# Performance work log

Measured on AMD Instinct MI355X. Metric: run time of the kernel, lower is better.

Reference implementation:

```python
import math
import jax, jax.numpy as jnp
from jax import lax
import numpy as np

D_MODEL = 1024
BATCH = 8
SEQ = 8192
DEPTH = 1

GRID_W = 64
CTX_LEN = 256
DA_HEADS = 8
DA_DH = 64
DA_DV = 2 * DA_DH
Q_BLOCK = 128
GLA_HEADS = 4
GLA_DK = D_MODEL // (2 * GLA_HEADS)
GLA_DV = D_MODEL // GLA_HEADS
GLA_GATE_RANK = 16
GLA_GATE_NORM = 16.0
GLA_CHUNK = 64
D_FF = 4 * D_MODEL
ROPE_THETA = 10000.0
ROPE_AXIS_DIM = DA_DH // 2
N_BRANCH = 2
N_MOD = 6
EPS = 1e-6
IN_WIDTHS = (DA_HEADS * 2 * DA_DH,
             DA_HEADS * 2 * DA_DH,
             DA_HEADS * DA_DV,
             GLA_HEADS * GLA_DK,
             GLA_HEADS * GLA_DK,
             GLA_HEADS * GLA_DV,
             2 * GLA_GATE_RANK,
             GLA_HEADS * GLA_DV,
             N_BRANCH * D_MODEL)
D_IN = sum(IN_WIDTHS)


def rms_norm(x, gain):
    xf = x.astype(jnp.float32)
    y = xf * lax.rsqrt(jnp.mean(xf * xf, axis=-1, keepdims=True) + EPS)
    return (y * gain.astype(jnp.float32)).astype(x.dtype)


def modulate(x, shift, scale):
    return x * (1.0 + scale) + shift


def axial_angles(T):
    rows = T // GRID_W
    r, col = jnp.meshgrid(jnp.arange(rows), jnp.arange(GRID_W), indexing='ij')
    inv = ROPE_THETA ** (-jnp.arange(0, ROPE_AXIS_DIM, 2, dtype=jnp.float32) / ROPE_AXIS_DIM)
    ang_r = r.reshape(-1, 1).astype(jnp.float32) * inv
    ang_c = col.reshape(-1, 1).astype(jnp.float32) * inv
    return ang_r, ang_c


def rotate_half_pairs(x, ang):
    cos = jnp.cos(ang)[:, None, None, :].astype(x.dtype)
    sin = jnp.sin(ang)[:, None, None, :].astype(x.dtype)
    x1, x2 = jnp.split(x, 2, axis=-1)
    return jnp.concatenate([x1 * cos - x2 * sin, x2 * cos + x1 * sin], axis=-1)


def axial_rope(x, ang_r, ang_c):
    return jnp.concatenate([rotate_half_pairs(x[..., :ROPE_AXIS_DIM], ang_r),
                            rotate_half_pairs(x[..., ROPE_AXIS_DIM:], ang_c)], axis=-1)


def diff_attend(q, k, v, lam):
    B, Tq = q.shape[:2]
    nblk = Tq // Q_BLOCK
    qb = q.reshape(B, nblk, Q_BLOCK, DA_HEADS, 2, DA_DH).swapaxes(0, 1)
    scale = DA_DH ** -0.5

    def block(qi):
        s = jnp.einsum('bqhcd,bkhcd->bhcqk', qi, k).astype(jnp.float32) * scale
        p = jax.nn.softmax(s, axis=-1)
        p = p[:, :, 0] - lam * p[:, :, 1]
        return jnp.einsum('bhqk,bkhe->bqhe', p.astype(v.dtype), v)

    o = lax.map(block, qb)
    return o.swapaxes(0, 1).reshape(B, Tq, DA_HEADS, DA_DV)


def gla_chunk_scan(q, k, v, g, state):
    B, H, T, _ = q.shape
    dv = v.shape[-1]
    n = T // GLA_CHUNK

    def chunks(a):
        return jnp.moveaxis(a.astype(jnp.float32).reshape(B, H, n, GLA_CHUNK, a.shape[-1]), 2, 0)

    tri = jnp.tril(jnp.ones((GLA_CHUNK, GLA_CHUNK), dtype=bool))[:, :, None]

    def step(S, inp):
        qc, kc, vc, gc = inp
        b = jnp.cumsum(gc, axis=2)
        o_inter = jnp.einsum('bhik,bhkv->bhiv', qc * jnp.exp(b), S)
        diff = b[:, :, :, None, :] - b[:, :, None, :, :]
        decay = jnp.where(tri, jnp.exp(jnp.where(tri, diff, 0.0)), 0.0)
        A = jnp.einsum('bhik,bhjk,bhijk->bhij', qc, kc, decay)
        o_intra = jnp.einsum('bhij,bhjv->bhiv', A, vc)
        b_last = b[:, :, -1:]
        S = jnp.exp(b_last)[:, :, 0, :, None] * S + jnp.einsum(
            'bhjk,bhjv->bhkv', kc * jnp.exp(b_last - b), vc)
        return S, o_inter + o_intra

    S, o = lax.scan(step, state.astype(jnp.float32), (chunks(q), chunks(k), chunks(v), chunks(g)))
    return jnp.moveaxis(o, 0, 2).reshape(B, H, T, dv), S


def gla_final_state(k, v, g):
    b = jnp.cumsum(g.astype(jnp.float32), axis=2)
    w = jnp.exp(b[:, :, -1:] - b)
    return jnp.einsum('bhtk,bhtv->bhkv', k.astype(jnp.float32) * w, v.astype(jnp.float32))


def flip_t(a):
    return jnp.flip(a, axis=2)


def gla_bidir(q, k, v, g_f, g_b, S_f, S_b):
    o_f, _ = gla_chunk_scan(q, k, v, g_f, S_f)
    o_b, _ = gla_chunk_scan(flip_t(q), flip_t(k), flip_t(v), flip_t(g_b), S_b)
    return o_f + flip_t(o_b)


def project(h, w_in, w_gate_up, b_gate_up):
    B, T = h.shape[:2]
    parts = jnp.split(h @ w_in, np.cumsum(IN_WIDTHS)[:-1].tolist(), axis=-1)
    da_q, da_k, da_v, gq, gk, gv, g_low, g_out, merge = parts
    da_q = da_q.reshape(B, T, DA_HEADS, 2, DA_DH)
    da_k = da_k.reshape(B, T, DA_HEADS, 2, DA_DH)
    da_v = da_v.reshape(B, T, DA_HEADS, DA_DV)

    def heads(a, d):
        return a.reshape(B, T, GLA_HEADS, d).transpose(0, 2, 1, 3)

    gq = heads(gq, GLA_DK) * (GLA_DK ** -0.5)
    gk = heads(gk, GLA_DK)
    gv = heads(gv, GLA_DV)
    gate = jnp.einsum('btzr,zrk->btzk', g_low.reshape(B, T, 2, GLA_GATE_RANK), w_gate_up) + b_gate_up
    gate = jax.nn.log_sigmoid(gate.astype(jnp.float32)) / GLA_GATE_NORM
    g_f = heads(gate[:, :, 0], GLA_DK)
    g_b = heads(gate[:, :, 1], GLA_DK)
    return da_q, da_k, da_v, gq, gk, gv, g_f, g_b, g_out, merge


def finish_and_merge(o_da, o_gla, g_out, merge, p, lam_init):
    B, T = o_da.shape[:2]
    y_da = (rms_norm(o_da, p['da_head_norm']) * (1.0 - lam_init)).reshape(B, T, DA_HEADS * DA_DV)
    o_gla = jnp.swapaxes(o_gla, 1, 2).astype(g_out.dtype)
    y_gla = (rms_norm(o_gla, p['gla_head_norm'])
             * jax.nn.silu(g_out.reshape(B, T, GLA_HEADS, GLA_DV))).reshape(B, T, GLA_HEADS * GLA_DV)
    gates = jax.nn.sigmoid(merge).reshape(B, T, N_BRANCH, D_MODEL)
    y = gates[:, :, 0] * (y_da @ p['w_branch_da']) + gates[:, :, 1] * (y_gla @ p['w_branch_gla'])
    return y @ p['w_out']


def sq_relu_mlp(h, w_ff1, w_ff2):
    return jnp.square(jax.nn.relu(h @ w_ff1)) @ w_ff2


def trunk_layer(x, ctx, mod_lat, mod_ctx, p, layer_idx, update_ctx):
    T = x.shape[1]
    lam_init = 0.8 - 0.6 * math.exp(-0.3 * layer_idx)
    f32 = jnp.float32
    lam = (jnp.exp(jnp.sum(p['lambda_q1'].astype(f32) * p['lambda_k1'].astype(f32)))
           - jnp.exp(jnp.sum(p['lambda_q2'].astype(f32) * p['lambda_k2'].astype(f32))) + lam_init)
    sh1, sc1, gt1, sh2, sc2, gt2 = jnp.split(mod_lat, N_MOD, axis=-1)
    csh1, csc1, cgt1, csh2, csc2, cgt2 = jnp.split(mod_ctx, N_MOD, axis=-1)

    h = modulate(rms_norm(x, p['pre_norm1']), sh1, sc1)
    hc = modulate(rms_norm(ctx, p['pre_norm1']), csh1, csc1)
    da_q, da_k, da_v, gq, gk, gv, g_f, g_b, g_out, merge = project(h, p['w_in'], p['w_gate_up'], p['b_gate_up'])
    cda_q, cda_k, cda_v, cgq, cgk, cgv, cg_f, cg_b, cg_out, cmerge = project(hc, p['w_in'], p['w_gate_up'], p['b_gate_up'])

    ang_r, ang_c = axial_angles(T)
    q_lat = axial_rope(da_q, ang_r, ang_c)
    k_lat = axial_rope(da_k, ang_r, ang_c)
    k_all = jnp.concatenate([k_lat, cda_k], axis=1)
    v_all = jnp.concatenate([da_v, cda_v], axis=1)
    o_da = diff_attend(q_lat, k_all, v_all, lam)

    S_f = gla_final_state(cgk, cgv, cg_f)
    S_b = gla_final_state(flip_t(cgk), flip_t(cgv), flip_t(cg_b))
    o_gla = gla_bidir(gq, gk, gv, g_f, g_b, S_f, S_b)

    y = finish_and_merge(o_da, o_gla, g_out, merge, p, lam_init)
    x_new = x + gt1 * rms_norm(y, p['post_norm1'])

    h2 = modulate(rms_norm(x_new, p['pre_norm2']), sh2, sc2)
    x_new = x_new + gt2 * rms_norm(sq_relu_mlp(h2, p['w_ff1'], p['w_ff2']), p['post_norm2'])

    if update_ctx:
        o_da_c = diff_attend(cda_q, cda_k, cda_v, lam)
        zero_state = jnp.zeros_like(S_f)
        o_gla_c = gla_bidir(cgq, cgk, cgv, cg_f, cg_b, zero_state, zero_state)
        yc = finish_and_merge(o_da_c, o_gla_c, cg_out, cmerge, p, lam_init)
        ctx = ctx + cgt1 * rms_norm(yc, p['post_norm1'])
        hc2 = modulate(rms_norm(ctx, p['pre_norm2']), csh2, csc2)
        ctx = ctx + cgt2 * rms_norm(sq_relu_mlp(hc2, p['w_ff1'], p['w_ff2']), p['post_norm2'])
    return x_new, ctx


def setup_inputs(seed: int = 0) -> dict:
    key = jax.random.key(seed)
    ks = jax.random.split(key, 26)
    D = D_MODEL
    nrm = jax.random.normal
    f32 = jnp.float32

    def gain(k, d):
        return 1.0 + 0.05 * nrm(k, (DEPTH, d), f32)

    return {
        'x': nrm(ks[0], (BATCH, SEQ, D), f32),
        'c': nrm(ks[1], (BATCH, D), f32),
        'ctx': nrm(ks[2], (BATCH, CTX_LEN, D), f32),
        'c_ctx': nrm(ks[3], (D,), f32),
        'w_mod': nrm(ks[4], (DEPTH, D, N_MOD * D), f32) * (0.5 * D ** -0.5),
        'b_mod': 0.01 * nrm(ks[5], (DEPTH, N_MOD * D), f32),
        'pre_norm1': gain(ks[6], D),
        'w_in': nrm(ks[7], (DEPTH, D, D_IN), f32) * D ** -0.5,
        'w_gate_up': nrm(ks[8], (DEPTH, 2, GLA_GATE_RANK, GLA_HEADS * GLA_DK), f32) * GLA_GATE_RANK ** -0.5,
        'b_gate_up': 0.1 * nrm(ks[9], (DEPTH, 2, GLA_HEADS * GLA_DK), f32),
        'lambda_q1': 0.1 * nrm(ks[10], (DEPTH, DA_DH), f32),
        'lambda_k1': 0.1 * nrm(ks[11], (DEPTH, DA_DH), f32),
        'lambda_q2': 0.1 * nrm(ks[12], (DEPTH, DA_DH), f32),
        'lambda_k2': 0.1 * nrm(ks[13], (DEPTH, DA_DH), f32),
        'da_head_norm': gain(ks[14], DA_DV),
        'gla_head_norm': gain(ks[15], GLA_DV),
        'w_branch_da': nrm(ks[16], (DEPTH, DA_HEADS * DA_DV, D), f32) * (DA_HEADS * DA_DV) ** -0.5,
        'w_branch_gla': nrm(ks[17], (DEPTH, GLA_HEADS * GLA_DV, D), f32) * (GLA_HEADS * GLA_DV) ** -0.5,
        'w_out': nrm(ks[18], (DEPTH, D, D), f32) * D ** -0.5,
        'post_norm1': gain(ks[19], D),
        'pre_norm2': gain(ks[20], D),
        'w_ff1': nrm(ks[21], (DEPTH, D, D_FF), f32) * D ** -0.5,
        'w_ff2': nrm(ks[22], (DEPTH, D_FF, D), f32) * D_FF ** -0.5,
        'post_norm2': gain(ks[23], D),
    }


def reference(x, c, ctx, c_ctx, w_mod, b_mod, pre_norm1, w_in, w_gate_up, b_gate_up,
              lambda_q1, lambda_k1, lambda_q2, lambda_k2, da_head_norm, gla_head_norm,
              w_branch_da, w_branch_gla, w_out, post_norm1, pre_norm2, w_ff1, w_ff2, post_norm2):
    for layer in range(DEPTH):
        mod_lat = (jax.nn.silu(c) @ w_mod[layer] + b_mod[layer])[:, None, :]
        mod_ctx = (jax.nn.silu(c_ctx) @ w_mod[layer] + b_mod[layer])[None, None, :]
        p = {
            'pre_norm1': pre_norm1[layer], 'w_in': w_in[layer],
            'w_gate_up': w_gate_up[layer], 'b_gate_up': b_gate_up[layer],
            'lambda_q1': lambda_q1[layer], 'lambda_k1': lambda_k1[layer],
            'lambda_q2': lambda_q2[layer], 'lambda_k2': lambda_k2[layer],
            'da_head_norm': da_head_norm[layer], 'gla_head_norm': gla_head_norm[layer],
            'w_branch_da': w_branch_da[layer], 'w_branch_gla': w_branch_gla[layer],
            'w_out': w_out[layer], 'post_norm1': post_norm1[layer],
            'pre_norm2': pre_norm2[layer], 'w_ff1': w_ff1[layer], 'w_ff2': w_ff2[layer],
            'post_norm2': post_norm2[layer],
        }
        x, ctx = trunk_layer(x, ctx, mod_lat, mod_ctx, p, layer, layer + 1 < DEPTH)
    return x
```

## Files before the change

kernel.hip:

```cpp
#include <hip/hip_runtime.h>
#include <hip/hip_cooperative_groups.h>
#include <cstdio>
namespace cg = cooperative_groups;

typedef unsigned short bf16_t;
typedef short bf16x8 __attribute__((ext_vector_type(8)));
typedef float f32x16 __attribute__((ext_vector_type(16)));
typedef float f32x4 __attribute__((ext_vector_type(4)));
typedef float f32x2 __attribute__((ext_vector_type(2)));
typedef __bf16 bf2_t __attribute__((ext_vector_type(2)));
typedef _Float16 h4_t __attribute__((ext_vector_type(4)));

#define DI __device__ __forceinline__
#define MFMA32(a, b, c) __builtin_amdgcn_mfma_f32_32x32x16_bf16((a), (b), (c), 0, 0, 0)

constexpr int NT = 512;
constexpr int TLAT = 8192, NB = 8, NLAT = 65536, NROW = 67584, TKV = 8448;
constexpr float EPS = 1e-6f;
constexpr size_t MiB = 1048576;
constexpr size_t OFF_WIN = 0;
constexpr size_t OFF_WDA = OFF_WIN + 8448ull * 1024 * 2;
constexpr size_t OFF_WGLA = OFF_WDA + 2 * MiB;
constexpr size_t OFF_WOUT = OFF_WGLA + 2 * MiB;
constexpr size_t OFF_WFF1 = OFF_WOUT + 2 * MiB;
// ... 266 lines not shown
    return fmaxf(__uint_as_float(r[0]), __uint_as_float(r[1]));
}
DI float xhalf_sum(float v) {
    typedef unsigned u32x2 __attribute__((ext_vector_type(2)));
    const unsigned u = __float_as_uint(v);
    const u32x2 r = __builtin_amdgcn_permlane32_swap(u, u, false, false);
    return __uint_as_float(r[0]) + __uint_as_float(r[1]);
}
template <class Epi>
DI void gemm_panel(const bf16_t* A, int lda, const bf16_t* B, int ldb, int K, int panel, int NTl, char* smem, Epi& epi) {
    for (int nt = 0; nt < NTl; ++nt)
        gemm_tile<false>(A, lda, B, ldb, K, panel * 256, nt * 256, nt == 0, nt + 1 < NTl, panel * 256, (nt + 1) * 256, smem, epi);
}

DI float quad_sum(float v) { v += __shfl_xor(v, 16); v += __shfl_xor(v, 32); return v; }
struct EpiIn {
    bf16_t *Q, *Kk, *Vt, *gq, *gk, *gvT, *sg, *mg; float* glow; const float* rope; float* kmax;
    static DI bool is_vt(int nt) { return (nt >= 8 && nt < 12) || (nt >= 16 && nt < 20); }
    DI void vt(int row0, int col, const f32x4& v) const {
        int b, t;
        if (row0 < NLAT) { b = row0 >> 13; t = row0 & 8191; } else { const int r2 = row0 - NLAT; b = r2 >> 8; t = TLAT + (r2 & 255); }
        bf16_t* dst;
        if (col < 3072) { const int c = col - 2048; dst = Vt + (size_t)((b * 8 + (c >> 7)) * 128 + (c & 127)) * TKV + t; }
        else { const int c = col - 4096; dst = gvT + (size_t)((b * 4 + (c >> 8)) * 256 + (c & 255)) * TKV + t; }
        uint2 u; u.x = pk2(v[0], v[1]); u.y = pk2(v[2], v[3]);
        *(uint2*)dst = u;
    }
    DI void operator()(int row, int cb, const f32x4 (&v)[4], int q) const {
        if (cb >= 8224) return;
        const bool lat = row < NLAT;
        int b, t;
        if (lat) { b = row >> 13; t = row & 8191; } else { const int r2 = row - NLAT; b = r2 >> 8; t = TLAT + (r2 & 255); }
        if (cb < 2048) {
            const bool isq = cb < 1024;
            if (isq && !lat) return;
            const int c = cb & 1023, head = c >> 7, comp = (c >> 6) & 1;
            f32x4 o[4];
            if (lat) {
#pragma unroll
                for (int half = 0; half < 2; ++half) {
                    const int pos = half ? (t & 63) : (t >> 6);
                    const f32x4 c4 = *(const f32x4*)(rope + pos * 16 + 4 * q), s4 = *(const f32x4*)(rope + 2048 + pos * 16 + 4 * q);
#pragma unroll
                    for (int j = 0; j < 4; ++j) {
                        const float x1 = v[2 * half][j], x2 = v[2 * half + 1][j];
                        o[2 * half][j] = x1 * c4[j] - x2 * s4[j];
                        o[2 * half + 1][j] = x2 * c4[j] + x1 * s4[j];
                    }
                }
            } else {
#pragma unroll
                for (int ni = 0; ni < 4; ++ni) o[ni] = v[ni];
            }
            if (!isq) {
#pragma unroll
                for (int half = 0; half < 2; ++half) {
                    float ssq = 0.f;
#pragma unroll
                    for (int j = 0; j < 4; ++j) ssq += o[2 * half][j] * o[2 * half][j] + o[2 * half + 1][j] * o[2 * half + 1][j];
                    ssq = quad_sum(ssq);
#pragma unroll
                    for (int of = 8; of >= 1; of >>= 1) ssq = fmaxf(ssq, __shfl_xor(ssq, of));
                    if ((threadIdx.x & 63) == 0) atomicMax((unsigned*)(kmax + ((b * 8 + head) * 2 + comp) * 2 + half), __float_as_uint(ssq));
                }
            }
            const float scl = isq ? 0.125f * 1.4426950408889634f : 1.0f;
            bf16_t* dst = isq ? Q + ((size_t)((b * 8 + head) * 2 + comp) * TLAT + t) * 64 : Kk + ((size_t)((b * 8 + head) * 2 + comp) * TKV + t) * 64;
#pragma unroll
            for (int ni = 0; ni < 4; ++ni) {
                uint2 u; u.x = pk2(o[ni][0] * scl, o[ni][1] * scl); u.y = pk2(o[ni][2] * scl, o[ni][3] * scl);
                *(uint2*)(dst + 16 * ni + 4 * q) = u;
            }
        } else if (cb < 3072) {
        } else if (cb < 4096) {
            const bool isq = cb < 3584;
            if (isq && !lat) return;
            const int c = (cb - 3072) & 511;
            const float scl = isq ? 0.08838834764831845f : 1.0f;
            bf16_t* dst = (isq ? gq : gk) + (size_t)row * 512 + c;
#pragma unroll
            for (int ni = 0; ni < 4; ++ni) {
                uint2 u; u.x = pk2(v[ni][0] * scl, v[ni][1] * scl); u.y = pk2(v[ni][2] * scl, v[ni][3] * scl);
                *(uint2*)(dst + 16 * ni + 4 * q) = u;
            }
        } else if (cb < 5120) {
        } else if (cb < 6144) {
            if (!lat) return;
            bf16_t* dst = sg + (size_t)row * 1024 + (cb - 5120);
#pragma unroll
            for (int ni = 0; ni < 4; ++ni) {
                float s[4];
#pragma unroll
                for (int j = 0; j < 4; ++j) { const float xx = v[ni][j]; s[j] = xx * sigmoidf_(xx); }
                uint2 u; u.x = pk2(s[0], s[1]); u.y = pk2(s[2], s[3]);
                *(uint2*)(dst + 16 * ni + 4 * q) = u;
            }
        } else if (cb < 8192) {
            if (!lat) return;
            bf16_t* dst = mg + (size_t)row * 2048 + (cb - 6144);
#pragma unroll
            for (int ni = 0; ni < 4; ++ni) {
                uint2 u; u.x = pk2(sigmoidf_(v[ni][0]), sigmoidf_(v[ni][1])); u.y = pk2(sigmoidf_(v[ni][2]), sigmoidf_(v[ni][3]));
                *(uint2*)(dst + 16 * ni + 4 * q) = u;
            }
        } else {
            float* dst = glow + (size_t)row * 32;
#pragma unroll
            for (int ni = 0; ni < 2; ++ni) *(f32x4*)(dst + 16 * ni + 4 * q) = v[ni];
        }
    }
};

struct EpiGate0 {
    bf16_t* mg;
    DI void operator()(int row, int cb, const f32x4 (&v)[4], int q) const {
#pragma unroll
        for (int ni = 0; ni < 4; ++ni) {
            const int col = cb + 16 * ni + 4 * q;
            const uint2 m = *(const uint2*)(mg + (size_t)row * 2048 + col);
            uint2 u; u.x = pk2(v[ni][0] * bflo(m.x), v[ni][1] * bfhi(m.x)); u.y = pk2(v[ni][2] * bflo(m.y), v[ni][3] * bfhi(m.y));
            *(uint2*)(mg + (size_t)row * 2048 + col) = u;
        }
    }
};
struct EpiGate1 {
    bf16_t* Y; const bf16_t* mg;
    DI void operator()(int row, int cb, const f32x4 (&v)[4], int q) const {
#pragma unroll
        for (int ni = 0; ni < 4; ++ni) {
            const int col = cb + 16 * ni + 4 * q;
            const uint2 m = *(const uint2*)(mg + (size_t)row * 2048 + 1024 + col);
            const uint2 pr = *(const uint2*)(mg + (size_t)row * 2048 + col);
            uint2 u; u.x = pk2(bflo(pr.x) + v[ni][0] * bflo(m.x), bfhi(pr.x) + v[ni][1] * bfhi(m.x));
            u.y = pk2(bflo(pr.y) + v[ni][2] * bflo(m.y), bfhi(pr.y) + v[ni][3] * bfhi(m.y));
            *(uint2*)(Y + (size_t)row * 1024 + col) = u;
        }
    }
};
template <int ACT>
struct EpiStore {
    bf16_t* O; int ldo;
    DI void operator()(int row, int cb, const f32x4 (&v)[4], int q) const {
#pragma unroll
        for (int ni = 0; ni < 4; ++ni) {
            float s[4];
#pragma unroll
            for (int j = 0; j < 4; ++j) { float xx = v[ni][j]; if (ACT == 1) { xx = fmaxf(xx, 0.f); xx = xx * xx; } s[j] = xx; }
            uint2 u; u.x = pk2(s[0], s[1]); u.y = pk2(s[2], s[3]);
            *(uint2*)(O + (size_t)row * ldo + cb + 16 * ni + 4 * q) = u;
        }
    }
};

DI int kappa(int r) { return (r & ~12) | ((r & 4) << 1) | ((r & 8) >> 1); }

DI float max16(const f32x16& s) {
    const float a = fmaxf(fmaxf(fmaxf(s[0], s[1]), fmaxf(s[2], s[3])), fmaxf(fmaxf(s[4], s[5]), fmaxf(s[6], s[7])));
    const float b = fmaxf(fmaxf(fmaxf(s[8], s[9]), fmaxf(s[10], s[11])), fmaxf(fmaxf(s[12], s[13]), fmaxf(s[14], s[15])));
    return fmaxf(a, b);
}

template <bool FAST>
DI void attn_kloop(char* smem, char* sdst, const bf16_t* gk0, const bf16_t* gk1, const bf16_t* gv, int comp, int krow, int ksw, int vsw, int l31, int hh,
                   const bf16x8 (&qf)[4], f32x16 (&O)[4], float& m, float& l) {
#define ATT_STAGE(buf, kt_) do { _Pragma("unroll") for (int jj = 0; jj < 2; ++jj) { \
            GLDS16(gk0 + (size_t)((kt_) * 128 + 64 * jj) * 64, sdst + (buf) * 65536 + jj * 8192); \
            GLDS16(gk1 + (size_t)((kt_) * 128 + 64 * jj) * 64, sdst + (buf) * 65536 + 16384 + jj * 8192); } \
            _Pragma("unroll") for (int jj = 0; jj < 4; ++jj) GLDS16(gv + (size_t)(32 * jj) * TKV + (kt_) * 128, sdst + (buf) * 65536 + 32768 + jj * 8192); } while (0)
    ATT_STAGE(0, 0);
    asm volatile("s_waitcnt vmcnt(0)" ::: "memory");
    __syncthreads();
    f32x16 sinit;
#pragma unroll
    for (int e = 0; e < 16; ++e) sinit[e] = FAST ? -m : 0.f;
    constexpr int NKT = TKV / 128;
    for (int kt = 0; kt < NKT; ++kt) {
        const int cur = kt & 1;
        if (kt + 1 < NKT) ATT_STAGE(cur ^ 1, kt + 1);
        const char* sb = smem + cur * 65536;
        const char* skc = sb + comp * 16384;
        if (FAST) {
            bf16x8 kf[4];
#pragma unroll
            for (int ks = 0; ks < 4; ++ks) kf[ks] = *(const bf16x8*)(skc + krow * 128 + (((2 * ks + hh) ^ ksw) << 4));
            f32x16 Sn = MFMA32(kf[0], qf[0], sinit);
            Sn = MFMA32(kf[1], qf[1], Sn); Sn = MFMA32(kf[2], qf[2], Sn); Sn = MFMA32(kf[3], qf[3], Sn);
#pragma unroll
            for (int sub = 0; sub < 4; ++sub) {
                const f32x16 Sc = Sn;
                bf16x8 va[4], vb[4];
#pragma unroll
                for (int dt = 0; dt < 4; ++dt) va[dt] = *(const bf16x8*)(sb + 32768 + (32 * dt + l31) * 256 + (((4 * sub + hh) ^ vsw) << 4));
                if (sub < 3) {
#pragma unroll
                    for (int ks = 0; ks < 4; ++ks) kf[ks] = *(const bf16x8*)(skc + (32 * (sub + 1) + krow) * 128 + (((2 * ks + hh) ^ ksw) << 4));
                }
                __builtin_amdgcn_sched_barrier(0);
                float pv[16];
#pragma unroll
                for (int e = 0; e < 16; ++e) { pv[e] = __builtin_amdgcn_exp2f(Sc[e]); l += pv[e]; }
                typedef unsigned u32x4 __attribute__((ext_vector_type(4)));
                const u32x4 ua = {pk2(pv[0], pv[1]), pk2(pv[2], pv[3]), pk2(pv[4], pv[5]), pk2(pv[6], pv[7])};
                const u32x4 ub = {pk2(pv[8], pv[9]), pk2(pv[10], pv[11]), pk2(pv[12], pv[13]), pk2(pv[14], pv[15])};
                const bf16x8 pb0 = __builtin_bit_cast(bf16x8, ua), pb1 = __builtin_bit_cast(bf16x8, ub);
#pragma unroll
                for (int dt = 0; dt < 4; ++dt) vb[dt] = *(const bf16x8*)(sb + 32768 + (32 * dt + l31) * 256 + (((4 * sub + 2 + hh) ^ vsw) << 4));
                __builtin_amdgcn_sched_barrier(0);
                if (sub < 3) {
                    O[0] = MFMA32(va[0], pb0, O[0]); Sn = MFMA32(kf[0], qf[0], sinit);
                    O[1] = MFMA32(va[1], pb0, O[1]); Sn = MFMA32(kf[1], qf[1], Sn);
                    O[2] = MFMA32(va[2], pb0, O[2]); Sn = MFMA32(kf[2], qf[2], Sn);
                    O[3] = MFMA32(va[3], pb0, O[3]); Sn = MFMA32(kf[3], qf[3], Sn);
                } else {
                    O[0] = MFMA32(va[0], pb0, O[0]); O[1] = MFMA32(va[1], pb0, O[1]); O[2] = MFMA32(va[2], pb0, O[2]); O[3] = MFMA32(va[3], pb0, O[3]);
                }
                O[0] = MFMA32(vb[0], pb1, O[0]); O[1] = MFMA32(vb[1], pb1, O[1]); O[2] = MFMA32(vb[2], pb1, O[2]); O[3] = MFMA32(vb[3], pb1, O[3]);
            }
        } else {
        f32x16 S[4];
#pragma unroll
        for (int sub = 0; sub < 4; ++sub) {
#pragma unroll
            for (int ks = 0; ks < 4; ++ks) {
                const bf16x8 kf = *(const bf16x8*)(skc + (32 * sub + krow) * 128 + (((2 * ks + hh) ^ ksw) << 4));
                S[sub] = MFMA32(kf, qf[ks], ks == 0 ? sinit : S[sub]);
            }
        }
        {
            float mt = fmaxf(fmaxf(max16(S[0]), max16(S[1])), fmaxf(max16(S[2]), max16(S[3])));
            mt = xhalf_max(mt);
            if (__any(mt > m + 8.0f)) {
                const float mn = fmaxf(m, mt);
                const float al = __builtin_amdgcn_exp2f(m - mn);
                l *= al;
#pragma unroll
                for (int d = 0; d < 4; ++d)
#pragma unroll
                    for (int e = 0; e < 16; ++e) O[d][e] *= al;
                m = mn;
            }
        }
#pragma unroll
        for (int sub = 0; sub < 4; ++sub) {
            float pv[16];
#pragma unroll
            for (int e = 0; e < 16; ++e) { pv[e] = __builtin_amdgcn_exp2f(S[sub][e] - m); l += pv[e]; }
            typedef unsigned u32x4 __attribute__((ext_vector_type(4)));
            const u32x4 ua = {pk2(pv[0], pv[1]), pk2(pv[2], pv[3]), pk2(pv[4], pv[5]), pk2(pv[6], pv[7])};
            const u32x4 ub = {pk2(pv[8], pv[9]), pk2(pv[10], pv[11]), pk2(pv[12], pv[13]), pk2(pv[14], pv[15])};
            const bf16x8 pb0 = __builtin_bit_cast(bf16x8, ua), pb1 = __builtin_bit_cast(bf16x8, ub);
#pragma unroll
            for (int dt = 0; dt < 4; ++dt) {
                const char* vr = sb + 32768 + (32 * dt + l31) * 256;
                const bf16x8 v0 = *(const bf16x8*)(vr + (((4 * sub + hh) ^ vsw) << 4));
                const bf16x8 v1 = *(const bf16x8*)(vr + (((4 * sub + 2 + hh) ^ vsw) << 4));
                O[dt] = MFMA32(v0, pb0, O[dt]);
                O[dt] = MFMA32(v1, pb1, O[dt]);
            }
        }
        }
        asm volatile("s_waitcnt vmcnt(0)" ::: "memory");
        __syncthreads();
    }
#undef ATT_STAGE
}

DI void phase_attn(const Params& p, char* smem) {
    const int tid = get_tid(), lane = tid & 63, w = tid >> 6, l31 = lane & 31, hh = lane >> 5;
    const int g = w >> 1, comp = w & 1;
    const bf16_t* Q = (const bf16_t*)(p.ws + R_Q);
    const bf16_t* Kk = (const bf16_t*)(p.ws + R_K);
    const bf16_t* Vt = (const bf16_t*)(p.ws + R_VT);
    const float* kmax = (const float*)(p.ws + OFF_KMAX);
    bf16_t* YDA = (bf16_t*)(p.ws + R_H);
    float d1 = 0.f, d2 = 0.f;
    for (int i = 0; i < 64; ++i) { d1 += p.lq1[i] * p.lk1[i]; d2 += p.lq2[i] * p.lk2[i]; }
    const float lam = __expf(d1) - __expf(d2) + 0.2f;
    const int krs = 8 * w + (lane >> 3), kcs = (lane & 7) ^ (4 * (w & 1) + (lane >> 4));
    const int vrs = 4 * w + (lane >> 4), vcs = (lane & 15) ^ ((4 * w + (lane >> 4)) & 15);
    const int krow = kappa(l31);
    const int ksw = (krow >> 1) & 7, vsw = l31 & 15;
    float* xbuf = (float*)smem + g * 4096;
    char* sdst = smem + w * 1024;
    for (int id = blockIdx.x; id < 4096; id += gridDim.x) {
        const int x = id & 7, j = id >> 3, bh = (j >> 6) * 8 + x, qt = j & 63;
        const int b = bh >> 3, h = bh & 7;
        const bf16_t* qp = Q + ((size_t)(bh * 2 + comp) * TLAT + qt * 128 + g * 32 + l31) * 64 + hh * 8;
        bf16x8 qf[4];
#pragma unroll
        for (int ks = 0; ks < 4; ++ks) qf[ks] = *(const bf16x8*)(qp + ks * 16);
        float qn = 0.f;
#pragma unroll
        for (int ks = 0; ks < 4; ++ks)
#pragma unroll
            for (int e = 0; e < 8; ++e) { const float qv = __uint_as_float(((unsigned)(unsigned short)qf[ks][e]) << 16); qn += qv * qv; }
        qn = xhalf_sum(qn);
        const float kb = sqrtf(kmax[(bh * 2 + comp) * 2] + kmax[(bh * 2 + comp) * 2 + 1]);
        const float mb = sqrtf(qn) * kb * 1.01f + 1e-3f;
        const bf16_t* gk0 = Kk + ((size_t)(bh * 2 + 0) * TKV + krs) * 64 + kcs * 8;
        const bf16_t* gk1 = gk0 + (size_t)TKV * 64;
        const bf16_t* gv = Vt + ((size_t)bh * 128 + vrs) * TKV + vcs * 8;
        f32x16 O[4];
#pragma unroll
        for (int d = 0; d < 4; ++d)
#pragma unroll
            for (int e = 0; e < 16; ++e) O[d][e] = 0.f;
        float m, l = 0.f;
        const int slow = __syncthreads_or(!(mb <= 60.0f));
        if (!slow) { m = mb; attn_kloop<true>(smem, sdst, gk0, gk1, gv, comp, krow, ksw, vsw, l31, hh, qf, O, m, l); }
        else { m = -INFINITY; attn_kloop<false>(smem, sdst, gk0, gk1, gv, comp, krow, ksw, vsw, l31, hh, qf, O, m, l); }
        l = xhalf_sum(l);
        if (comp == 1) {
            const float i1 = lam / l;
#pragma unroll
            for (int d = 0; d < 4; ++d)
#pragma unroll
                for (int e = 0; e < 16; ++e) xbuf[(d * 16 + e) * 64 + lane] = O[d][e] * i1;
        }
        __syncthreads();
        if (comp == 0) {
            const float i0 = 1.0f / l;
            float ss = 0.f;
#pragma unroll
            for (int d = 0; d < 4; ++d)
#pragma unroll
                for (int e = 0; e < 16; ++e) { const float o = O[d][e] * i0 - xbuf[(d * 16 + e) * 64 + lane]; O[d][e] = o; ss += o * o; }
            ss = xhalf_sum(ss);
            const float rs = rsqrtf(ss * (1.0f / 128.0f) + EPS) * 0.8f;
            const int t = qt * 128 + g * 32 + l31;
            bf16_t* dst = YDA + ((size_t)b * TLAT + t) * 1024 + h * 128;
#pragma unroll
            for (int d = 0; d < 4; ++d)
#pragma unroll
                for (int gg = 0; gg < 4; ++gg) {
                    const int dv = 32 * d + 8 * gg + 4 * hh;
                    const f32x4 hn = *(const f32x4*)(p.da_hn + dv);
                    uint2 u; u.x = pk2(O[d][4 * gg] * rs * hn.x, O[d][4 * gg + 1] * rs * hn.y); u.y = pk2(O[d][4 * gg + 2] * rs * hn.z, O[d][4 * gg + 3] * rs * hn.w);
                    *(uint2*)(dst + dv) = u;
                }
        }
    }
}

DI void phase_gate(const Params& p, char* smem) {
    const int tid = get_tid();
    const float* glow = (const float*)(p.ws + OFF_GLOW);
    float* sg = (float*)smem;
    float wf[16], wb[16];
#pragma unroll
    for (int r = 0; r < 16; ++r) { wf[r] = p.w_gate_up[(size_t)r * 512 + tid]; wb[r] = p.w_gate_up[(size_t)(16 + r) * 512 + tid]; }
    const float biasf = p.b_gate_up[tid], biasb = p.b_gate_up[512 + tid];
    _Float16* BF = (_Float16*)(p.ws + R_BF);
    _Float16* BB = (_Float16*)(p.ws + R_BB);
    for (int ch = blockIdx.x; ch < 1056; ch += gridDim.x) {
        __syncthreads();
        *(f32x4*)(sg + tid * 4) = *(const f32x4*)(glow + (size_t)ch * 2048 + tid * 4);
        __syncthreads();
        float run = 0.f;
#pragma unroll 4
        for (int i = 0; i < 64; ++i) {
            const float* gl = sg + i * 32;
            float a = biasf;
#pragma unroll
            for (int r = 0; r < 16; ++r) a = fmaf(gl[r], wf[r], a);
            const float ls = fminf(a, 0.f) - __logf(1.0f + __expf(-fabsf(a)));
            run += ls * (1.0f / 16.0f);
            BF[(size_t)(ch * 64 + i) * 512 + tid] = (_Float16)run;
        }
        run = 0.f;
#pragma unroll 4
        for (int i = 63; i >= 0; --i) {
            const float* gl = sg + i * 32 + 16;
            float a = biasb;
#pragma unroll
            for (int r = 0; r < 16; ++r) a = fmaf(gl[r], wb[r], a);
            const float ls = fminf(a, 0.f) - __logf(1.0f + __expf(-fabsf(a)));
            run += ls * (1.0f / 16.0f);
            BB[(size_t)(ch * 64 + i) * 512 + tid] = (_Float16)run;
        }
    }
}

struct GlaRegs { uint2 k[2][2], q[2][2], bb[2][2], bl[2][2]; uint4 v[4]; };

DI void phase_gla(const Params& p, char* smem) {
    const int tid = get_tid(), lane = tid & 63, w = tid >> 6, l31 = lane & 31, hh = lane >> 5;
    const int unit = blockIdx.x, dir = unit & 1, bh = unit >> 1, b = bh >> 2, h = bh & 3;
    const bf16_t* gq = (const bf16_t*)(p.ws + R_GQ);
    const bf16_t* gk = (const bf16_t*)(p.ws + R_GK);
    const bf16_t* gvT = (const bf16_t*)(p.ws + R_GVT) + (size_t)bh * 256 * TKV;
    const _Float16* B16 = (const _Float16*)(p.ws + (dir ? R_BB : R_BF));
    bf16_t* Oo = (bf16_t*)(p.ws + (dir ? R_OB : R_OF));
    char* sQt = smem;
    char* sKt = smem + 16384;
    char* sKh = smem + 32768;
    char* sVT = smem + 49152;
    char* sA = smem + 81920;
    float* sD = (float*)(smem + 90112);
    f32x16 S[4];
#pragma unroll
    for (int k = 0; k < 4; ++k)
#pragma unroll
        for (int e = 0; e < 16; ++e) S[k][e] = 0.f;
    const int sw = (l31 >> 1) & 7;
    GlaRegs R;
    auto chunk_info = [&](int step, int& rowbase, int& tcol, bool& emit) {
        if (step < 4) { const int cc = dir ? 3 - step : step; rowbase = NLAT + b * 256 + cc * 64; tcol = TLAT + cc * 64; emit = false; }
        else { const int cc = dir ? 127 - (step - 4) : step - 4; rowbase = b * TLAT + cc * 64; tcol = cc * 64; emit = true; }
    };
    auto load_chunk = [&](int step) {
        int rowbase, tcol; bool emit; chunk_info(step, rowbase, tcol, emit);
        const int rl = rowbase + (dir ? 0 : 63);
#pragma unroll
        for (int i = 0; i < 2; ++i) {
            const int item = tid + NT * i, tok = item >> 4, c = item & 15, d0 = 16 * (c >> 1) + 4 * (c & 1);
            const size_t ro = (size_t)(rowbase + tok) * 512 + h * 128 + d0;
            R.k[i][0] = *(const uint2*)(gk + ro); R.k[i][1] = *(const uint2*)(gk + ro + 8);
            if (emit) { R.q[i][0] = *(const uint2*)(gq + ro); R.q[i][1] = *(const uint2*)(gq + ro + 8); }
            else { R.q[i][0] = make_uint2(0, 0); R.q[i][1] = make_uint2(0, 0); }
            R.bb[i][0] = *(const uint2*)(B16 + ro); R.bb[i][1] = *(const uint2*)(B16 + ro + 8);
            const size_t rlo = (size_t)rl * 512 + h * 128 + d0;
            R.bl[i][0] = *(const uint2*)(B16 + rlo); R.bl[i][1] = *(const uint2*)(B16 + rlo + 8);
        }
#pragma unroll
        for (int i = 0; i < 4; ++i) R.v[i] = *(const uint4*)(gvT + (size_t)((tid >> 3) + 64 * i) * TKV + tcol + (tid & 7) * 8);
    };
    auto stage_chunk = [&]() {
#pragma unroll
        for (int i = 0; i < 2; ++i) {
            const int item = tid + NT * i, tok = item >> 4, c = item & 15, d0 = 16 * (c >> 1) + 4 * (c & 1);
            float qo[8], ko[8];
#pragma unroll
            for (int g = 0; g < 2; ++g) {
                const h4_t bv = __builtin_bit_cast(h4_t, R.bb[i][g]), lv = __builtin_bit_cast(h4_t, R.bl[i][g]);
                const float kk[4] = {bflo(R.k[i][g].x), bfhi(R.k[i][g].x), bflo(R.k[i][g].y), bfhi(R.k[i][g].y)};
                const float qq[4] = {bflo(R.q[i][g].x), bfhi(R.q[i][g].x), bflo(R.q[i][g].y), bfhi(R.q[i][g].y)};
#pragma unroll
                for (int j = 0; j < 4; ++j) {
                    const float bb = (float)bv[j], bl = (float)lv[j];
                    qo[4 * g + j] = qq[j] * __expf(bb);
                    ko[4 * g + j] = kk[j] * __expf(-bb);
                    const float kh = kk[j] * __expf(bl - bb);
                    const int dk = d0 + 8 * g + j;
                    *(bf16_t*)(sKh + dk * 128 + ((((tok >> 3) ^ ((dk >> 1) & 7))) << 4) + (tok & 7) * 2) = bf1(kh);
                    if (tok == 0) sD[dk] = __expf(bl);
                }
            }
            const int po = tok * 256 + ((c ^ (tok & 15)) << 4);
            uint4 uq, uk;
            uq.x = pk2(qo[0], qo[1]); uq.y = pk2(qo[2], qo[3]); uq.z = pk2(qo[4], qo[5]); uq.w = pk2(qo[6], qo[7]);
            uk.x = pk2(ko[0], ko[1]); uk.y = pk2(ko[2], ko[3]); uk.z = pk2(ko[4], ko[5]); uk.w = pk2(ko[6], ko[7]);
            *(uint4*)(sQt + po) = uq; *(uint4*)(sKt + po) = uk;
        }
#pragma unroll
        for (int i = 0; i < 4; ++i) {
            const int row = (tid >> 3) + 64 * i, scn = tid & 7;
            *(uint4*)(sVT + row * 128 + ((scn ^ ((row >> 1) & 7)) << 4)) = R.v[i];
        }
    };
    load_chunk(0);
    for (int step = 0; step < 132; ++step) {
        int rowbase, tcol; bool emit; chunk_info(step, rowbase, tcol, emit);
        stage_chunk();
        __syncthreads();
        if (step + 1 < 132) load_chunk(step + 1);
        const int dvb = 32 * w;
        if (emit) {
            if (w < 4) {
                const int ti = w >> 1, tj = w & 1;
                f32x16 a;
#pragma unroll
                for (int e = 0; e < 16; ++e) a[e] = 0.f;
                const bool dead = dir ? (tj < ti) : (tj > ti);
                if (!dead) {
#pragma unroll
                    for (int ks = 0; ks < 8; ++ks) {
                        const int ri = 32 * ti + l31, rj = 32 * tj + l31, c = 2 * ks + hh;
                        const bf16x8 af = *(const bf16x8*)(sQt + ri * 256 + ((c ^ (ri & 15)) << 4));
                        const bf16x8 bf = *(const bf16x8*)(sKt + rj * 256 + ((c ^ (rj & 15)) << 4));
                        a = MFMA32(af, bf, a);
                    }
                }
                const int jj = 32 * tj + l31;
#pragma unroll
                for (int e = 0; e < 16; ++e) {
                    const int ii = 32 * ti + (e & 3) + 8 * (e >> 2) + 4 * hh;
                    const bool keep = dir ? (jj >= ii) : (jj <= ii);
                    *(bf16_t*)(sA + ii * 128 + ((((jj >> 3) ^ ((ii >> 1) & 7))) << 4) + (jj & 7) * 2) = bf1(keep ? a[e] : 0.f);
                }
            }
            f32x16 o[2];
#pragma unroll
// ... 225 lines not shown
```

Measured before the change: 8.525 ms.

## Switch differential-attention inner loop from 32x32 to 16x16 MFMA tiles

Rewrites the attention K-loop to use 16x16x32 bf16 MFMA instructions: each wave now handles two 16-row query sub-tiles, with new K/V LDS fragment addressing, swizzles and quad-level reductions. The slow path also switches to a per-sub-block online max with exact rescaling in place of the threshold check. The aim is a better MFMA/exp interleave and a different register footprint, at the cost of issuing more, smaller MFMA instructions and reworking the swizzle indexing.

New measurement: 8.282 ms. 1.03x faster.

```diff
diff --git a/kernel.hip b/kernel.hip
--- a/kernel.hip
+++ b/kernel.hip
@@ -442,27 +442,28 @@
     }
 };
 
-DI int kappa(int r) { return (r & ~12) | ((r & 4) << 1) | ((r & 8) >> 1); }
-
-DI float max16(const f32x16& s) {
-    const float a = fmaxf(fmaxf(fmaxf(s[0], s[1]), fmaxf(s[2], s[3])), fmaxf(fmaxf(s[4], s[5]), fmaxf(s[6], s[7])));
-    const float b = fmaxf(fmaxf(fmaxf(s[8], s[9]), fmaxf(s[10], s[11])), fmaxf(fmaxf(s[12], s[13]), fmaxf(s[14], s[15])));
-    return fmaxf(a, b);
+DI float quad_max(float v) { v = fmaxf(v, __shfl_xor(v, 16)); v = fmaxf(v, __shfl_xor(v, 32)); return v; }
+DI bf16x8 pack8(const f32x4& a, const f32x4& b) {
+    typedef unsigned u32x4 __attribute__((ext_vector_type(4)));
+    const u32x4 u = {pk2(a[0], a[1]), pk2(a[2], a[3]), pk2(b[0], b[1]), pk2(b[2], b[3])};
+    return __builtin_bit_cast(bf16x8, u);
 }
 
 template <bool FAST>
-DI void attn_kloop(char* smem, char* sdst, const bf16_t* gk0, const bf16_t* gk1, const bf16_t* gv, int comp, int krow, int ksw, int vsw, int l31, int hh,
-                   const bf16x8 (&qf)[4], f32x16 (&O)[4], float& m, float& l) {
+DI void attn_kloop(char* smem, char* sdst, const bf16_t* gk0, const bf16_t* gk1, const bf16_t* gv, int comp, int krow0, int ksw, int l15, int qd,
+                   const bf16x8 (&qf)[2][2], f32x4 (&O)[2][8], float (&m)[2], float (&l)[2]) {
 #define ATT_STAGE(buf, kt_) do { _Pragma("unroll") for (int jj = 0; jj < 2; ++jj) { \
             GLDS16(gk0 + (size_t)((kt_) * 128 + 64 * jj) * 64, sdst + (buf) * 65536 + jj * 8192); \
             GLDS16(gk1 + (size_t)((kt_) * 128 + 64 * jj) * 64, sdst + (buf) * 65536 + 16384 + jj * 8192); } \
             _Pragma("unroll") for (int jj = 0; jj < 4; ++jj) GLDS16(gv + (size_t)(32 * jj) * TKV + (kt_) * 128, sdst + (buf) * 65536 + 32768 + jj * 8192); } while (0)
+#define KFRAG(sub_, t_, kd_) (*(const bf16x8*)(skc + (32 * (sub_) + krow0 + 4 * (t_)) * 128 + (((4 * (kd_) + qd) ^ ksw) << 4)))
+#define VFRAG(sub_, dt_) (*(const bf16x8*)(sb + 32768 + (16 * (dt_) + l15) * 256 + (((4 * (sub_) + qd) ^ l15) << 4)))
     ATT_STAGE(0, 0);
     asm volatile("s_waitcnt vmcnt(0)" ::: "memory");
     __syncthreads();
-    f32x16 sinit;
-#pragma unroll
-    for (int e = 0; e < 16; ++e) sinit[e] = FAST ? -m : 0.f;
+    f32x4 sinit[2];
+#pragma unroll
+    for (int qt = 0; qt < 2; ++qt) { const float v0 = FAST ? -m[qt] : 0.f; sinit[qt] = (f32x4){v0, v0, v0, v0}; }
     constexpr int NKT = TKV / 128;
     for (int kt = 0; kt < NKT; ++kt) {
         const int cur = kt & 1;
@@ -470,93 +471,100 @@
         const char* sb = smem + cur * 65536;
         const char* skc = sb + comp * 16384;
         if (FAST) {
-            bf16x8 kf[4];
-#pragma unroll
-            for (int ks = 0; ks < 4; ++ks) kf[ks] = *(const bf16x8*)(skc + krow * 128 + (((2 * ks + hh) ^ ksw) << 4));
-            f32x16 Sn = MFMA32(kf[0], qf[0], sinit);
-            Sn = MFMA32(kf[1], qf[1], Sn); Sn = MFMA32(kf[2], qf[2], Sn); Sn = MFMA32(kf[3], qf[3], Sn);
+            bf16x8 kf[2][2];
+#pragma unroll
+            for (int t = 0; t < 2; ++t)
+#pragma unroll
+                for (int kd = 0; kd < 2; ++kd) kf[t][kd] = KFRAG(0, t, kd);
+            f32x4 Sn[2][2];
+#pragma unroll
+            for (int qt = 0; qt < 2; ++qt)
+#pragma unroll
+                for (int t = 0; t < 2; ++t) { Sn[qt][t] = MFMA16(kf[t][0], qf[qt][0], sinit[qt]); Sn[qt][t] = MFMA16(kf[t][1], qf[qt][1], Sn[qt][t]); }
 #pragma unroll
             for (int sub = 0; sub < 4; ++sub) {
-                const f32x16 Sc = Sn;
+                f32x4 Sc[2][2];
+#pragma unroll
+                for (int qt = 0; qt < 2; ++qt)
+#pragma unroll
+                    for (int t = 0; t < 2; ++t) Sc[qt][t] = Sn[qt][t];
                 bf16x8 va[4], vb[4];
 #pragma unroll
-                for (int dt = 0; dt < 4; ++dt) va[dt] = *(const bf16x8*)(sb + 32768 + (32 * dt + l31) * 256 + (((4 * sub + hh) ^ vsw) << 4));
+                for (int dt = 0; dt < 4; ++dt) va[dt] = VFRAG(sub, dt);
                 if (sub < 3) {
 #pragma unroll
-                    for (int ks = 0; ks < 4; ++ks) kf[ks] = *(const bf16x8*)(skc + (32 * (sub + 1) + krow) * 128 + (((2 * ks + hh) ^ ksw) << 4));
+                    for (int t = 0; t < 2; ++t)
+#pragma unroll
+                        for (int kd = 0; kd < 2; ++kd) kf[t][kd] = KFRAG(sub + 1, t, kd);
                 }
                 __builtin_amdgcn_sched_barrier(0);
-                float pv[16];
-#pragma unroll
-                for (int e = 0; e < 16; ++e) { pv[e] = __builtin_amdgcn_exp2f(Sc[e]); l += pv[e]; }
-                typedef unsigned u32x4 __attribute__((ext_vector_type(4)));
-                const u32x4 ua = {pk2(pv[0], pv[1]), pk2(pv[2], pv[3]), pk2(pv[4], pv[5]), pk2(pv[6], pv[7])};
-                const u32x4 ub = {pk2(pv[8], pv[9]), pk2(pv[10], pv[11]), pk2(pv[12], pv[13]), pk2(pv[14], pv[15])};
-                const bf16x8 pb0 = __builtin_bit_cast(bf16x8, ua), pb1 = __builtin_bit_cast(bf16x8, ub);
-#pragma unroll
-                for (int dt = 0; dt < 4; ++dt) vb[dt] = *(const bf16x8*)(sb + 32768 + (32 * dt + l31) * 256 + (((4 * sub + 2 + hh) ^ vsw) << 4));
+                bf16x8 pb[2];
+#pragma unroll
+                for (int qt = 0; qt < 2; ++qt) {
+                    f32x4 p0, p1;
+#pragma unroll
+                    for (int i = 0; i < 4; ++i) { p0[i] = __builtin_amdgcn_exp2f(Sc[qt][0][i]); p1[i] = __builtin_amdgcn_exp2f(Sc[qt][1][i]); l[qt] += p0[i] + p1[i]; }
+                    pb[qt] = pack8(p0, p1);
+                }
+#pragma unroll
+                for (int dt = 0; dt < 4; ++dt) vb[dt] = VFRAG(sub, 4 + dt);
                 __builtin_amdgcn_sched_barrier(0);
-                if (sub < 3) {
-                    O[0] = MFMA32(va[0], pb0, O[0]); Sn = MFMA32(kf[0], qf[0], sinit);
-                    O[1] = MFMA32(va[1], pb0, O[1]); Sn = MFMA32(kf[1], qf[1], Sn);
-                    O[2] = MFMA32(va[2], pb0, O[2]); Sn = MFMA32(kf[2], qf[2], Sn);
-                    O[3] = MFMA32(va[3], pb0, O[3]); Sn = MFMA32(kf[3], qf[3], Sn);
-                } else {
-                    O[0] = MFMA32(va[0], pb0, O[0]); O[1] = MFMA32(va[1], pb0, O[1]); O[2] = MFMA32(va[2], pb0, O[2]); O[3] = MFMA32(va[3], pb0, O[3]);
-                }
-                O[0] = MFMA32(vb[0], pb1, O[0]); O[1] = MFMA32(vb[1], pb1, O[1]); O[2] = MFMA32(vb[2], pb1, O[2]); O[3] = MFMA32(vb[3], pb1, O[3]);
+#pragma unroll
+                for (int dt = 0; dt < 4; ++dt) {
+                    O[0][dt] = MFMA16(va[dt], pb[0], O[0][dt]);
+                    O[1][dt] = MFMA16(va[dt], pb[1], O[1][dt]);
+                    if (sub < 3) Sn[dt >> 1][dt & 1] = MFMA16(kf[dt & 1][0], qf[dt >> 1][0], sinit[dt >> 1]);
+                }
+#pragma unroll
+                for (int dt = 0; dt < 4; ++dt) {
+                    O[0][4 + dt] = MFMA16(vb[dt], pb[0], O[0][4 + dt]);
+                    O[1][4 + dt] = MFMA16(vb[dt], pb[1], O[1][4 + dt]);
+                    if (sub < 3) Sn[dt >> 1][dt & 1] = MFMA16(kf[dt & 1][1], qf[dt >> 1][1], Sn[dt >> 1][dt & 1]);
+                }
             }
         } else {
-        f32x16 S[4];
-#pragma unroll
-        for (int sub = 0; sub < 4; ++sub) {
-#pragma unroll
-            for (int ks = 0; ks < 4; ++ks) {
-                const bf16x8 kf = *(const bf16x8*)(skc + (32 * sub + krow) * 128 + (((2 * ks + hh) ^ ksw) << 4));
-                S[sub] = MFMA32(kf, qf[ks], ks == 0 ? sinit : S[sub]);
-            }
-        }
-        {
-            float mt = fmaxf(fmaxf(max16(S[0]), max16(S[1])), fmaxf(max16(S[2]), max16(S[3])));
-            mt = xhalf_max(mt);
-            if (__any(mt > m + 8.0f)) {
-                const float mn = fmaxf(m, mt);
-                const float al = __builtin_amdgcn_exp2f(m - mn);
-                l *= al;
-#pragma unroll
-                for (int d = 0; d < 4; ++d)
-#pragma unroll
-                    for (int e = 0; e < 16; ++e) O[d][e] *= al;
-                m = mn;
-            }
-        }
-#pragma unroll
-        for (int sub = 0; sub < 4; ++sub) {
-            float pv[16];
-#pragma unroll
-            for (int e = 0; e < 16; ++e) { pv[e] = __builtin_amdgcn_exp2f(S[sub][e] - m); l += pv[e]; }
-            typedef unsigned u32x4 __attribute__((ext_vector_type(4)));
-            const u32x4 ua = {pk2(pv[0], pv[1]), pk2(pv[2], pv[3]), pk2(pv[4], pv[5]), pk2(pv[6], pv[7])};
-            const u32x4 ub = {pk2(pv[8], pv[9]), pk2(pv[10], pv[11]), pk2(pv[12], pv[13]), pk2(pv[14], pv[15])};
-            const bf16x8 pb0 = __builtin_bit_cast(bf16x8, ua), pb1 = __builtin_bit_cast(bf16x8, ub);
-#pragma unroll
-            for (int dt = 0; dt < 4; ++dt) {
-                const char* vr = sb + 32768 + (32 * dt + l31) * 256;
-                const bf16x8 v0 = *(const bf16x8*)(vr + (((4 * sub + hh) ^ vsw) << 4));
-                const bf16x8 v1 = *(const bf16x8*)(vr + (((4 * sub + 2 + hh) ^ vsw) << 4));
-                O[dt] = MFMA32(v0, pb0, O[dt]);
-                O[dt] = MFMA32(v1, pb1, O[dt]);
-            }
-        }
+#pragma unroll 1
+            for (int sub = 0; sub < 4; ++sub) {
+                f32x4 S[2][2];
+#pragma unroll
+                for (int qt = 0; qt < 2; ++qt)
+#pragma unroll
+                    for (int t = 0; t < 2; ++t) { S[qt][t] = MFMA16(KFRAG(sub, t, 0), qf[qt][0], sinit[qt]); S[qt][t] = MFMA16(KFRAG(sub, t, 1), qf[qt][1], S[qt][t]); }
+                bf16x8 pb[2];
+#pragma unroll
+                for (int qt = 0; qt < 2; ++qt) {
+                    float mt = fmaxf(fmaxf(fmaxf(S[qt][0][0], S[qt][0][1]), fmaxf(S[qt][0][2], S[qt][0][3])), fmaxf(fmaxf(S[qt][1][0], S[qt][1][1]), fmaxf(S[qt][1][2], S[qt][1][3])));
+                    mt = quad_max(mt);
+                    if (mt > m[qt]) {
+                        const float al = __builtin_amdgcn_exp2f(m[qt] - mt);
+                        l[qt] *= al;
+#pragma unroll
+                        for (int dt = 0; dt < 8; ++dt) O[qt][dt] *= al;
+                        m[qt] = mt;
+                    }
+                    f32x4 p0, p1;
+#pragma unroll
+                    for (int i = 0; i < 4; ++i) { p0[i] = __builtin_amdgcn_exp2f(S[qt][0][i] - m[qt]); p1[i] = __builtin_amdgcn_exp2f(S[qt][1][i] - m[qt]); l[qt] += p0[i] + p1[i]; }
+                    pb[qt] = pack8(p0, p1);
+                }
+#pragma unroll
+                for (int dt = 0; dt < 8; ++dt) {
+                    const bf16x8 vf = VFRAG(sub, dt);
+                    O[0][dt] = MFMA16(vf, pb[0], O[0][dt]);
+                    O[1][dt] = MFMA16(vf, pb[1], O[1][dt]);
+                }
+            }
         }
         asm volatile("s_waitcnt vmcnt(0)" ::: "memory");
         __syncthreads();
     }
 #undef ATT_STAGE
+#undef KFRAG
+#undef VFRAG
 }
 
 DI void phase_attn(const Params& p, char* smem) {
-    const int tid = get_tid(), lane = tid & 63, w = tid >> 6, l31 = lane & 31, hh = lane >> 5;
+    const int tid = get_tid(), lane = tid & 63, w = tid >> 6, l15 = lane & 15, qd = lane >> 4;
     const int g = w >> 1, comp = w & 1;
     const bf16_t* Q = (const bf16_t*)(p.ws + R_Q);
     const bf16_t* Kk = (const bf16_t*)(p.ws + R_K);
@@ -566,68 +574,75 @@
     float d1 = 0.f, d2 = 0.f;
     for (int i = 0; i < 64; ++i) { d1 += p.lq1[i] * p.lk1[i]; d2 += p.lq2[i] * p.lk2[i]; }
     const float lam = __expf(d1) - __expf(d2) + 0.2f;
-    const int krs = 8 * w + (lane >> 3), kcs = (lane & 7) ^ (4 * (w & 1) + (lane >> 4));
+    const int krs = 8 * w + (lane >> 3), kcs = (lane & 7) ^ (((lane >> 4) & 1) | ((w & 3) << 1));
     const int vrs = 4 * w + (lane >> 4), vcs = (lane & 15) ^ ((4 * w + (lane >> 4)) & 15);
-    const int krow = kappa(l31);
-    const int ksw = (krow >> 1) & 7, vsw = l31 & 15;
+    const int krow0 = 8 * (l15 >> 2) + (l15 & 3);
+    const int ksw = ((l15 >> 1) & 1) | (((l15 >> 2) & 3) << 1);
     float* xbuf = (float*)smem + g * 4096;
     char* sdst = smem + w * 1024;
     for (int id = blockIdx.x; id < 4096; id += gridDim.x) {
-        const int x = id & 7, j = id >> 3, bh = (j >> 6) * 8 + x, qt = j & 63;
+        const int x = id & 7, j = id >> 3, bh = (j >> 6) * 8 + x, qti = j & 63;
         const int b = bh >> 3, h = bh & 7;
-        const bf16_t* qp = Q + ((size_t)(bh * 2 + comp) * TLAT + qt * 128 + g * 32 + l31) * 64 + hh * 8;
-        bf16x8 qf[4];
-#pragma unroll
-        for (int ks = 0; ks < 4; ++ks) qf[ks] = *(const bf16x8*)(qp + ks * 16);
-        float qn = 0.f;
-#pragma unroll
-        for (int ks = 0; ks < 4; ++ks)
-#pragma unroll
-            for (int e = 0; e < 8; ++e) { const float qv = __uint_as_float(((unsigned)(unsigned short)qf[ks][e]) << 16); qn += qv * qv; }
-        qn = xhalf_sum(qn);
+        bf16x8 qf[2][2];
+        float mb[2];
         const float kb = sqrtf(kmax[(bh * 2 + comp) * 2] + kmax[(bh * 2 + comp) * 2 + 1]);
-        const float mb = sqrtf(qn) * kb * 1.01f + 1e-3f;
+#pragma unroll
+        for (int qt = 0; qt < 2; ++qt) {
+            const bf16_t* qp = Q + ((size_t)(bh * 2 + comp) * TLAT + qti * 128 + g * 32 + 16 * qt + l15) * 64 + qd * 8;
+            qf[qt][0] = *(const bf16x8*)qp; qf[qt][1] = *(const bf16x8*)(qp + 32);
+            float qn = 0.f;
+#pragma unroll
+            for (int kd = 0; kd < 2; ++kd)
+#pragma unroll
+                for (int e = 0; e < 8; ++e) { const float qv = __uint_as_float(((unsigned)(unsigned short)qf[qt][kd][e]) << 16); qn += qv * qv; }
+            qn = quad_sum(qn);
+            mb[qt] = sqrtf(qn) * kb * 1.01f + 1e-3f;
+        }
         const bf16_t* gk0 = Kk + ((size_t)(bh * 2 + 0) * TKV + krs) * 64 + kcs * 8;
         const bf16_t* gk1 = gk0 + (size_t)TKV * 64;
         const bf16_t* gv = Vt + ((size_t)bh * 128 + vrs) * TKV + vcs * 8;
-        f32x16 O[4];
-#pragma unroll
-        for (int d = 0; d < 4; ++d)
-#pragma unroll
-            for (int e = 0; e < 16; ++e) O[d][e] = 0.f;
-        float m, l = 0.f;
-        const int slow = __syncthreads_or(!(mb <= 60.0f));
-        if (!slow) { m = mb; attn_kloop<true>(smem, sdst, gk0, gk1, gv, comp, krow, ksw, vsw, l31, hh, qf, O, m, l); }
-        else { m = -INFINITY; attn_kloop<false>(smem, sdst, gk0, gk1, gv, comp, krow, ksw, vsw, l31, hh, qf, O, m, l); }
-        l = xhalf_sum(l);
+        f32x4 O[2][8];
+#pragma unroll
+        for (int qt = 0; qt < 2; ++qt)
+#pragma unroll
+            for (int d = 0; d < 8; ++d) O[qt][d] = (f32x4){0.f, 0.f, 0.f, 0.f};
+        float m[2], l[2] = {0.f, 0.f};
+        const int slow = __syncthreads_or(!(mb[0] <= 60.0f && mb[1] <= 60.0f));
+        if (!slow) { m[0] = mb[0]; m[1] = mb[1]; attn_kloop<true>(smem, sdst, gk0, gk1, gv, comp, krow0, ksw, l15, qd, qf, O, m, l); }
+        else { m[0] = -INFINITY; m[1] = -INFINITY; attn_kloop<false>(smem, sdst, gk0, gk1, gv, comp, krow0, ksw, l15, qd, qf, O, m, l); }
+        l[0] = quad_sum(l[0]); l[1] = quad_sum(l[1]);
         if (comp == 1) {
-            const float i1 = lam / l;
-#pragma unroll
-            for (int d = 0; d < 4; ++d)
-#pragma unroll
-                for (int e = 0; e < 16; ++e) xbuf[(d * 16 + e) * 64 + lane] = O[d][e] * i1;
+#pragma unroll
+            for (int qt = 0; qt < 2; ++qt) {
+                const float i1 = lam / l[qt];
+#pragma unroll
+                for (int d = 0; d < 8; ++d)
+#pragma unroll
+                    for (int i = 0; i < 4; ++i) xbuf[((qt * 8 + d) * 4 + i) * 64 + lane] = O[qt][d][i] * i1;
+            }
         }
         __syncthreads();
         if (comp == 0) {
-            const float i0 = 1.0f / l;
-            float ss = 0.f;
-#pragma unroll
-            for (int d = 0; d < 4; ++d)
-#pragma unroll
-                for (int e = 0; e < 16; ++e) { const float o = O[d][e] * i0 - xbuf[(d * 16 + e) * 64 + lane]; O[d][e] = o; ss += o * o; }
-            ss = xhalf_sum(ss);
-            const float rs = rsqrtf(ss * (1.0f / 128.0f) + EPS) * 0.8f;
-            const int t = qt * 128 + g * 32 + l31;
-            bf16_t* dst = YDA + ((size_t)b * TLAT + t) * 1024 + h * 128;
-#pragma unroll
-            for (int d = 0; d < 4; ++d)
-#pragma unroll
-                for (int gg = 0; gg < 4; ++gg) {
-                    const int dv = 32 * d + 8 * gg + 4 * hh;
+#pragma unroll
+            for (int qt = 0; qt < 2; ++qt) {
+                const float i0 = 1.0f / l[qt];
+                float ss = 0.f;
+#pragma unroll
+                for (int d = 0; d < 8; ++d)
+#pragma unroll
+                    for (int i = 0; i < 4; ++i) { const float o = O[qt][d][i] * i0 - xbuf[((qt * 8 + d) * 4 + i) * 64 + lane]; O[qt][d][i] = o; ss += o * o; }
+                ss = quad_sum(ss);
+                const float rs = rsqrtf(ss * (1.0f / 128.0f) + EPS) * 0.8f;
+                const int t = qti * 128 + g * 32 + 16 * qt + l15;
+                bf16_t* dst = YDA + ((size_t)b * TLAT + t) * 1024 + h * 128;
+#pragma unroll
+                for (int d = 0; d < 8; ++d) {
+                    const int dv = 16 * d + 4 * qd;
                     const f32x4 hn = *(const f32x4*)(p.da_hn + dv);
-                    uint2 u; u.x = pk2(O[d][4 * gg] * rs * hn.x, O[d][4 * gg + 1] * rs * hn.y); u.y = pk2(O[d][4 * gg + 2] * rs * hn.z, O[d][4 * gg + 3] * rs * hn.w);
+                    uint2 u; u.x = pk2(O[qt][d][0] * rs * hn.x, O[qt][d][1] * rs * hn.y); u.y = pk2(O[qt][d][2] * rs * hn.z, O[qt][d][3] * rs * hn.w);
                     *(uint2*)(dst + dv) = u;
                 }
+            }
         }
     }
 }
```
